# Performance work log

Hardware: AMD Instinct MI355X
Metric: run time of the kernel (lower is better)

## Reference

```python
import math
import jax, jax.numpy as jnp
from jax import lax

D_MODEL = 1024
BATCH = 16
SEQ = 256
DEPTH = 4
DEC_BATCH = 2
DEC_SEQ = 2048
PAST_LEN = 256

GRID_W = 64
N_MIXERS = 4
D_FF = 2816
CONV_W = 3
EPS = 1e-6
ROPE_BASE = 10000.0
Q_BLOCK = 128
NEG = -1e30

NA_HEADS = 16
NA_HD = 64
NA_WIN_R = 8
NA_WIN_C = 16
NA_QBLK = NA_WIN_C
NA_KCOLS = 2 * NA_WIN_C

GLA_HEADS = 4
GLA_DK = D_MODEL // 2 // GLA_HEADS
GLA_DV = D_MODEL // GLA_HEADS
GLA_HK = GLA_HEADS * GLA_DK
GLA_HV = GLA_HEADS * GLA_DV
GLA_GATE_RANK = 16
GLA_GATE_NORM = 16.0
GLA_CHUNK = 64

DIFF_HEADS = 8
DIFF_HD = D_MODEL // DIFF_HEADS // 2
DIFF_LAYER = 2
DIFF_LAMBDA_INIT = 0.8 - 0.6 * math.exp(-0.3 * DIFF_LAYER)

MLA_HEADS = 16
MLA_Q_RANK = 384
MLA_KV_RANK = 256
MLA_NOPE = 64
MLA_ROPE = 32
MLA_V = 64
MLA_QK = MLA_NOPE + MLA_ROPE


def rmsnorm(x, g):
    xf = x.astype(jnp.float32)
    y = xf * lax.rsqrt(jnp.mean(xf * xf, axis=-1, keepdims=True) + EPS)
    return (y * g.astype(jnp.float32)).astype(x.dtype)


def ada_mod(cvec, w, b):
    m = (jax.nn.silu(cvec) @ w + b)[..., None, :]
    return jnp.split(m, 6, axis=-1)


def modulate(h, shift, scale):
    return h * (1 + scale) + shift


def axial_rope_tables(n_tok, rdim):
    nf = rdim // 4
    freqs = ROPE_BASE ** (-jnp.arange(nf, dtype=jnp.float32) / nf)
    t = jnp.arange(n_tok)
    row = (t // GRID_W).astype(jnp.float32)
    col = (t % GRID_W).astype(jnp.float32)
    ang = jnp.stack([row[:, None] * freqs, col[:, None] * freqs], axis=1)
    return jnp.cos(ang), jnp.sin(ang)


def apply_rope(x, cos, sin):
    sh = x.shape
    xr = x.reshape(sh[:-1] + (2, 2, sh[-1] // 4)).astype(jnp.float32)
    x1, x2 = xr[..., 0, :], xr[..., 1, :]
    out = jnp.stack([x1 * cos - x2 * sin, x1 * sin + x2 * cos], axis=-2)
    return out.reshape(sh).astype(x.dtype)


def map_query_blocks(fn, q):
    b, h, n = q.shape[:3]
    qb = jnp.moveaxis(q.reshape((b, h, n // Q_BLOCK, Q_BLOCK) + q.shape[3:]), 2, 0)
    out = jnp.moveaxis(lax.map(fn, qb), 0, 2)
    return out.reshape(out.shape[:2] + (n,) + out.shape[4:])


def dense_attention(q, k, v, scale):
    def blk(qb):
        s = jnp.einsum('bhqd,bhkd->bhqk', qb, k).astype(jnp.float32) * scale
        p = jax.nn.softmax(s, axis=-1).astype(v.dtype)
        return jnp.einsum('bhqk,bhkd->bhqd', p, v)
    return map_query_blocks(blk, q)


def merge_heads(o, w_o):
    b, h, n, d = o.shape
    return jnp.transpose(o, (0, 2, 1, 3)).reshape(b, n, h * d) @ w_o


def conv_ffn(h, w_up, conv_w, conv_b, w_down):
    u = h @ w_up
    up = jnp.pad(u, ((0, 0), (1, 1), (0, 0)))
    u = up[:, :-2] * conv_w[0] + up[:, 1:-1] * conv_w[1] + up[:, 2:] * conv_w[2] + conv_b
    gate, val = jnp.split(u, 2, axis=-1)
    return (jax.nn.silu(gate) * val) @ w_down


def na_qkv(h, w_qkv, gq, gk):
    b, n, _ = h.shape
    qkv = jnp.transpose((h @ w_qkv).reshape(b, n, 3, NA_HEADS, NA_HD), (2, 0, 3, 1, 4))
    return rmsnorm(qkv[0], gq), rmsnorm(qkv[1], gk), qkv[2]


def na_latent(q, k, v, kc, vc, bias_table):
    b, h, n, d = q.shape
    rows = n // GRID_W
    wr = min(NA_WIN_R, rows)
    nb = GRID_W // NA_QBLK
    r = jnp.arange(rows)
    key_rows = jnp.clip(r - wr // 2, 0, rows - wr)[:, None] + jnp.arange(wr)
    c0 = jnp.arange(nb) * NA_QBLK
    key_cols = jnp.clip(c0 - NA_WIN_C // 2, 0, GRID_W - NA_KCOLS)[:, None] + jnp.arange(NA_KCOLS)
    q_cols = c0[:, None] + jnp.arange(NA_QBLK)
    win0 = jnp.clip(q_cols - NA_WIN_C // 2, 0, GRID_W - NA_WIN_C)[..., None]
    kcols_b = key_cols[:, None, :]
    valid = (kcols_b >= win0) & (kcols_b < win0 + NA_WIN_C)
    roff = key_rows - r[:, None] + NA_WIN_R - 1
    coff = jnp.clip(kcols_b - q_cols[..., None] + NA_WIN_C - 1, 0, 2 * NA_WIN_C - 2)
    bias = bias_table[:, roff[:, None, None, :, None], coff[None, :, :, None, :]].astype(jnp.float32)
    kr = key_rows[:, None, :, None]
    kcl = key_cols[None, :, None, :]
    kg = k.reshape(b, h, rows, GRID_W, d)[:, :, kr, kcl]
    vg = v.reshape(b, h, rows, GRID_W, d)[:, :, kr, kcl]
    qg = q.reshape(b, h, rows, nb, NA_QBLK, d)
    scale = d ** -0.5
    n_loc = wr * NA_KCOLS
    s_loc = jnp.einsum('bhrnqd,bhrnikd->bhrnqik', qg, kg).astype(jnp.float32) * scale + bias
    s_loc = jnp.where(valid[:, :, None, :], s_loc, NEG).reshape(b, h, rows, nb, NA_QBLK, n_loc)
    s_ctx = jnp.einsum('bhrnqd,bhld->bhrnql', qg, kc).astype(jnp.float32) * scale
    p = jax.nn.softmax(jnp.concatenate([s_loc, s_ctx], axis=-1), axis=-1).astype(v.dtype)
    o = (jnp.einsum('bhrnqk,bhrnkd->bhrnqd', p[..., :n_loc], vg.reshape(b, h, rows, nb, n_loc, d))
         + jnp.einsum('bhrnql,bhld->bhrnqd', p[..., n_loc:], vc))
    return o.reshape(b, h, n, d)


def gla_project(h, w_qkvg, w_g1, w_g2, b_g):
    b, n, _ = h.shape
    q, k, v, g = jnp.split(h @ w_qkvg, [GLA_HK, 2 * GLA_HK, 2 * GLA_HK + GLA_HV], axis=-1)
    heads = lambda x, dh: jnp.transpose(x.reshape(b, n, GLA_HEADS, dh), (0, 2, 1, 3))
    q = heads(q, GLA_DK) * (GLA_DK ** -0.5)
    k = heads(k, GLA_DK)
    v = heads(v, GLA_DV)
    lg = jnp.einsum('zbnr,zre->zbne', jnp.einsum('bnd,zdr->zbnr', h, w_g1), w_g2) + b_g[:, None, None, :]
    lg = jax.nn.log_sigmoid(lg.astype(jnp.float32)) / GLA_GATE_NORM
    lg = jnp.transpose(lg.reshape(2, b, n, GLA_HEADS, GLA_DK), (0, 1, 3, 2, 4))
    return q, k, v, g, lg


def gla_scan(q, k, v, lg, s0):
    b, h, n, _ = q.shape
    nc = n // GLA_CHUNK
    chunks = lambda x: jnp.moveaxis(x.reshape(b, h, nc, GLA_CHUNK, x.shape[-1]), 2, 0)
    lower = jnp.tril(jnp.ones((GLA_CHUNK, GLA_CHUNK), dtype=bool))[..., None]

    def step(s, inp):
        qc, kc, vc, gc = inp
        qf, kf, vf = qc.astype(jnp.float32), kc.astype(jnp.float32), vc.astype(jnp.float32)
        bcum = jnp.cumsum(gc, axis=2)
        inter = jnp.einsum('bhtk,bhkv->bhtv', qf * jnp.exp(bcum), s)
        dlt = bcum[:, :, :, None, :] - bcum[:, :, None, :, :]
        decay = jnp.where(lower, jnp.exp(jnp.minimum(dlt, 0.0)), 0.0)
        a = jnp.einsum('bhtk,bhsk,bhtsk->bhts', qf, kf, decay)
        intra = jnp.einsum('bhts,bhsv->bhtv', a, vf)
        btot = bcum[:, :, -1:, :]
        s_new = jnp.exp(btot[:, :, 0, :, None]) * s + jnp.einsum('bhsk,bhsv->bhkv', kf * jnp.exp(btot - bcum), vf)
        return s_new, inter + intra

    s_fin, o = lax.scan(step, s0.astype(jnp.float32), (chunks(q), chunks(k), chunks(v), chunks(lg)))
    o = jnp.moveaxis(o, 0, 2).reshape(b, h, n, v.shape[-1]).astype(v.dtype)
    return o, s_fin


def gla_bidir(q, k, v, lg, s_fwd, s_bwd):
    o_f, sf = gla_scan(q, k, v, lg[0], s_fwd)
    flip = lambda x: jnp.flip(x, axis=2)
    o_b, sb = gla_scan(flip(q), flip(k), flip(v), flip(lg[1]), s_bwd)
    return o_f + flip(o_b), sf, sb


def gla_out(o, g, g_norm, w_o):
    b, h, n, d = o.shape
    o = jnp.transpose(rmsnorm(o, g_norm), (0, 2, 1, 3)).reshape(b, n, h * d)
    return (o * jax.nn.silu(g)) @ w_o


def diff_qkv(h, w_qkv, gq, gk):
    b, n, _ = h.shape
    q, k, v = jnp.split(h @ w_qkv, 3, axis=-1)
    two = lambda x: jnp.transpose(x.reshape(b, n, 2, DIFF_HEADS, DIFF_HD), (0, 2, 3, 1, 4)).reshape(b, 2 * DIFF_HEADS, n, DIFF_HD)
    v = jnp.transpose(v.reshape(b, n, DIFF_HEADS, 2 * DIFF_HD), (0, 2, 1, 3))
    return rmsnorm(two(q), gq), rmsnorm(two(k), gk), v


def diff_attention(q, k, v, lam):
    scale = DIFF_HD ** -0.5

    def blk(qb):
        s = jnp.einsum('bhqd,bhkd->bhqk', qb, k).astype(jnp.float32) * scale
        p = jax.nn.softmax(s, axis=-1)
        p = p.reshape(p.shape[0], 2, DIFF_HEADS, p.shape[2], p.shape[3])
        a = (p[:, 0] - lam * p[:, 1]).astype(v.dtype)
        return jnp.einsum('bhqk,bhkd->bhqd', a, v)
    return map_query_blocks(blk, q)


def mla_queries(h, w_dq, g_qa, w_uq, g_q):
    b, n, _ = h.shape
    q = (rmsnorm(h @ w_dq, g_qa) @ w_uq).reshape(b, n, MLA_HEADS, MLA_QK)
    return rmsnorm(jnp.transpose(q, (0, 2, 1, 3)), g_q)


def mla_compress(h, w_dkv, g_kva):
    kv = h @ w_dkv
    return rmsnorm(kv[..., :MLA_KV_RANK], g_kva), kv[..., MLA_KV_RANK:]


def mla_expand(ckv, krope, w_ukv, g_k):
    b, n, _ = ckv.shape
    kv = jnp.transpose((ckv @ w_ukv).reshape(b, n, MLA_HEADS, MLA_NOPE + MLA_V), (0, 2, 1, 3))
    k = jnp.concatenate([kv[..., :MLA_NOPE], jnp.broadcast_to(krope[:, None], (b, MLA_HEADS, n, MLA_ROPE))], axis=-1)
    return rmsnorm(k, g_k), kv[..., MLA_NOPE:]


def rope_tail(x, cos, sin):
    return jnp.concatenate([x[..., :MLA_NOPE], apply_rope(x[..., MLA_NOPE:], cos, sin)], axis=-1)

# ... rest of the reference not shown
```

## Files before the change

### kernel.hip

```cpp
#include <hip/hip_runtime.h>
#include <hip/hip_cooperative_groups.h>
#include <stdint.h>
namespace cg = cooperative_groups;

typedef unsigned short bf16_t;
typedef __attribute__((ext_vector_type(8))) short bf16x8;
typedef __attribute__((ext_vector_type(4))) short bf16x4;
typedef __attribute__((ext_vector_type(16))) float f32x16;
#define DI __device__ __forceinline__
#define MFMA32(a, b, c) __builtin_amdgcn_mfma_f32_32x32x16_bf16((a), (b), (c), 0, 0, 0)

#ifndef REPMASK
#define REPMASK 0
#endif
constexpr size_t MB = 1ull << 20;
constexpr size_t W_NA_QKV = 0;
constexpr size_t W_NA_O = W_NA_QKV + 3072ull * 1024;
constexpr size_t W_GLA_QKVG = W_NA_O + 1024ull * 1024;
constexpr size_t W_GLA_O = W_GLA_QKVG + 3328ull * 1024;
constexpr size_t W_DIFF_QKV = W_GLA_O + 1024ull * 1024;
constexpr size_t W_DIFF_O = W_DIFF_QKV + 3072ull * 1024;
constexpr size_t W_MLA_DQKV = W_DIFF_O + 1024ull * 1024;
constexpr size_t W_MLA_UQ = W_MLA_DQKV + 768ull * 1024;
constexpr size_t W_MLA_UKV = W_MLA_UQ + 1536ull * 384;
// ... 271 lines not shown
#pragma unroll
    for (int a = 0; a < 2; ++a)
#pragma unroll
      for (int b = 0; b < 2; ++b)
#pragma unroll
        for (int m = 0; m < 4; ++m)
#pragma unroll
          for (int n = 0; n < 2; ++n) acc[a][b][m][n] = (f32x4){0.f, 0.f, 0.f, 0.f};
    cur = nxt; cA = nA; cB = nB; ++ui;
  }
  PG8_WAIT_V(0);
  if (wr == 0) PG8_BAR;
  PG8_BAR;
#undef PG8_SA
#undef PG8_SB
#undef PG8_STAGE
#undef PG8_LDA
#undef PG8_LDB
#undef PG8_MMA
#undef PG8_WAIT_V
#undef PG8_WAIT_L
#undef PG8_BAR
#undef PG8_SCHED
}
}

DI void gemm_store_phase(const bf16_t* A, const bf16_t* Bt, int M, int N, int K, bf16_t* C, int ldc, unsigned char* shm) {
  pg8::Gemm g; g.A = A; g.Bt = Bt; g.M = M; g.N = N; g.K = K; g.Kext = K;
  pg8::StaticOrder S; S.init(M, N, (int)gridDim.x, obid());
  pg8::EpiStore E; E.O = C; E.ldc = ldc; E.O1 = C;
  pg8::gemm_phase(( __attribute__((address_space(3))) unsigned char*)shm, g, S, E);
}
DI void gemm_store_sk_phase(const bf16_t* A, const bf16_t* Bt, int M, int N, int K, bf16_t* C, bf16_t* C1, int ldc, unsigned char* shm) {
  pg8::Gemm g; g.A = A; g.Bt = Bt; g.M = M; g.N = N; g.K = K; g.Kext = K / 2;
  pg8::SplitK2Order S; S.init(M, N, (int)gridDim.x, obid());
  pg8::EpiStore E; E.O = C; E.ldc = ldc; E.O1 = C1;
  pg8::gemm_phase(( __attribute__((address_space(3))) unsigned char*)shm, g, S, E);
}
DI void gemm_resid_phase(CPR p, const bf16_t* A, int K, const bf16_t* Bt, int l, int gate_off, bool first, bool splitk, unsigned char* shm, bool dummy = false) {
  pg8::Gemm g; g.A = A; g.Bt = Bt; g.M = 8192; g.N = 1024; g.K = K; g.Kext = splitk ? K / 2 : K;
  pg8::EpiResid E; E.xp = p.in[I_XP]; E.xs = p.in[I_XS]; E.out = p.out; E.mods_l = (const float*)(p.ws + OFF_MODS) + (size_t)l * 3 * 6144; E.gate_off = gate_off; E.first = first ? 1 : 0;
  E.p1 = (float*)(p.ws + OFF_BIG);
  if (dummy) { E.out = (float*)(p.ws + OFF_BIG) + 8388608; E.p1 = E.out; E.first = 0; }
  if (splitk) {
    pg8::SplitK2Order S; S.init(8192, 1024, (int)gridDim.x, obid());
    pg8::gemm_phase(( __attribute__((address_space(3))) unsigned char*)shm, g, S, E);
  } else {
    pg8::StaticOrder S; S.init(8192, 1024, (int)gridDim.x, obid());
    pg8::gemm_phase(( __attribute__((address_space(3))) unsigned char*)shm, g, S, E);
  }
}

DI void mods_item(CPR p, int it, char* smem) {
  const int tid = vtid();
  const int l = it / 96, n0 = (it % 96) * 64;
  float* sc = (float*)smem;
  float* red = sc + 3072;
  for (int i = tid; i < 3072; i += 256) {
    int rr = i >> 10, k = i & 1023;
    float cv = (rr == 0) ? p.in[I_CCTX][k] : p.in[I_C][(rr - 1) * 1024 + k];
    sc[i] = siluf(cv);
  }
  __syncthreads();
  const int cq = tid & 15, ks = tid >> 4;
  float a0[4] = {0, 0, 0, 0}, a1[4] = {0, 0, 0, 0}, a2[4] = {0, 0, 0, 0};
  const float* w = p.in[I_ADAW] + ((size_t)l * 1024 + ks * 64) * 6144 + n0 + cq * 4;
#pragma unroll 8
  for (int kk = 0; kk < 64; ++kk) {
    float4 w4 = *(const float4*)(w + (size_t)kk * 6144);
    int k = ks * 64 + kk;
    float s0 = sc[k], s1 = sc[1024 + k], s2 = sc[2048 + k];
    a0[0] += s0 * w4.x; a0[1] += s0 * w4.y; a0[2] += s0 * w4.z; a0[3] += s0 * w4.w;
    a1[0] += s1 * w4.x; a1[1] += s1 * w4.y; a1[2] += s1 * w4.z; a1[3] += s1 * w4.w;
    a2[0] += s2 * w4.x; a2[1] += s2 * w4.y; a2[2] += s2 * w4.z; a2[3] += s2 * w4.w;
  }
#pragma unroll
  for (int j = 0; j < 4; ++j) {
    red[(ks * 3 + 0) * 64 + cq * 4 + j] = a0[j];
    red[(ks * 3 + 1) * 64 + cq * 4 + j] = a1[j];
    red[(ks * 3 + 2) * 64 + cq * 4 + j] = a2[j];
  }
  __syncthreads();
  if (tid < 192) {
    int rr = tid >> 6, n = tid & 63;
    float s = 0.f;
#pragma unroll
    for (int k2 = 0; k2 < 16; ++k2) s += red[(k2 * 3 + rr) * 64 + n];
    float* mods = (float*)(p.ws + OFF_MODS);
    mods[(size_t)(l * 3 + rr) * 6144 + n0 + n] = s + p.in[I_ADAB][l * 6144 + n0 + n];
  }
  __syncthreads();
}

DI void conv_tile(CPR p, int t, char* smem) {
  const float* src = nullptr; size_t dsto = 0; int K = 0, N = 0, tt = -1;
  int rem = t;
#define JOB(SRC, DST, KK, NN) { int nt_ = ((KK) / 64) * (((NN) + 63) / 64); if (rem >= 0 && rem < nt_) { src = (SRC); dsto = (DST); K = (KK); N = (NN); tt = rem; } rem -= nt_; }
  JOB(p.in[I_NAQKV], W_NA_QKV, 1024, 3072)
  JOB(p.in[I_NAO], W_NA_O, 1024, 1024)
  JOB(p.in[I_GQKVG], W_GLA_QKVG, 1024, 3072)
  JOB(p.in[I_GG1], W_GLA_QKVG + 3072ull * 1024, 1024, 16)
  JOB(p.in[I_GG1] + 1024 * 16, W_GLA_QKVG + 3088ull * 1024, 1024, 16)
  JOB(p.in[I_GO], W_GLA_O, 1024, 1024)
  JOB(p.in[I_DQKV], W_DIFF_QKV, 1024, 3072)
  JOB(p.in[I_DO], W_DIFF_O, 1024, 1024)
  JOB(p.in[I_MDQ], W_MLA_DQKV, 1024, 384)
  JOB(p.in[I_MDKV], W_MLA_DQKV + 384ull * 1024, 1024, 288)
  JOB(p.in[I_MUQ], W_MLA_UQ, 384, 1536)
  JOB(p.in[I_MUKV], W_MLA_UKV, 256, 2048)
  JOB(p.in[I_MO], W_MLA_O, 1024, 1024)
  JOB(p.in[I_WUP] + 0ull * 1024 * 5632, W_UP + 0ull * 5632 * 1024, 1024, 5632)
  JOB(p.in[I_WUP] + 1ull * 1024 * 5632, W_UP + 1ull * 5632 * 1024, 1024, 5632)
  JOB(p.in[I_WUP] + 2ull * 1024 * 5632, W_UP + 2ull * 5632 * 1024, 1024, 5632)
  JOB(p.in[I_WUP] + 3ull * 1024 * 5632, W_UP + 3ull * 5632 * 1024, 1024, 5632)
  JOB(p.in[I_WDOWN] + 0ull * 2816 * 1024, W_DOWN + 0ull * 2816 * 1024, 2816, 1024)
  JOB(p.in[I_WDOWN] + 1ull * 2816 * 1024, W_DOWN + 1ull * 2816 * 1024, 2816, 1024)
  JOB(p.in[I_WDOWN] + 2ull * 2816 * 1024, W_DOWN + 2ull * 2816 * 1024, 2816, 1024)
  JOB(p.in[I_WDOWN] + 3ull * 2816 * 1024, W_DOWN + 3ull * 2816 * 1024, 2816, 1024)
#undef JOB
  if (tt < 0) return;
  const int tid = vtid();
  const int nnt = (N + 63) / 64;
  const int k0 = (tt / nnt) * 64, n0 = (tt % nnt) * 64;
  float* tl = (float*)smem;
#pragma unroll
  for (int i = 0; i < 4; ++i) {
    int id = tid + 256 * i, kr = id >> 4, c4 = id & 15;
    int n = n0 + c4 * 4;
    float4 v = make_float4(0.f, 0.f, 0.f, 0.f);
    if (n < N) v = *(const float4*)(src + (size_t)(k0 + kr) * N + n);
    tl[kr * 65 + c4 * 4 + 0] = v.x; tl[kr * 65 + c4 * 4 + 1] = v.y; tl[kr * 65 + c4 * 4 + 2] = v.z; tl[kr * 65 + c4 * 4 + 3] = v.w;
  }
  __syncthreads();
  bf16_t* dst = (bf16_t*)p.ws + dsto;
  const int n = tid & 63, kg = tid >> 6;
  if (n0 + n < N) {
#pragma unroll
    for (int g2 = 0; g2 < 2; ++g2) {
      int g = kg + 4 * g2;
      uint4 q;
      q.x = pack2(tl[(g * 8 + 0) * 65 + n], tl[(g * 8 + 1) * 65 + n]);
      q.y = pack2(tl[(g * 8 + 2) * 65 + n], tl[(g * 8 + 3) * 65 + n]);
      q.z = pack2(tl[(g * 8 + 4) * 65 + n], tl[(g * 8 + 5) * 65 + n]);
      q.w = pack2(tl[(g * 8 + 6) * 65 + n], tl[(g * 8 + 7) * 65 + n]);
      *(uint4*)(dst + (size_t)(n0 + n) * K + k0 + g * 8) = q;
    }
  }
  __syncthreads();
}
constexpr int CONV_TILES = 768 + 256 + 768 + 16 + 16 + 256 + 768 + 256 + 96 + 80 + 144 + 128 + 256 + 4 * 1408 + 4 * 704;

DI void phase0(CPR p, char* smem0) {
  char* smem = smem0 + (otid() >> 8) * 65536;
  for (int it = vbid(); it < 384 + 1024; it += nvb()) {
    if (it < 384) mods_item(p, it, smem);
    else conv_tile(p, it - 384, smem);
  }
}
DI void conv_ahead(CPR p, int l, char* smem0, int wg, int nwg) {
  char* smem = smem0 + (otid() >> 8) * 65536;
  const int vb = wg * 2 + (otid() >> 8), nv = nwg * 2;
  const int m0 = l == 0 ? 1024 : l == 1 ? 2080 : 3104, m1 = l == 0 ? 2080 : l == 1 ? 3104 : l == 2 ? 3808 : 3104;
  const int nm = m1 - m0;
  const int nmods = 0;
  const int total = nmods + 1408 + 704 + nm;
  for (int t0 = vb; t0 < total; t0 += nv) {
    if (t0 < nmods) { mods_item(p, 96 + t0, smem); continue; }
    const int t = t0 - nmods;
    int tile = t < 1408 ? 3808 + 1408 * l + t : (t < 2112 ? 9440 + 704 * l + (t - 1408) : m0 + (t - 2112));
    conv_tile(p, tile, smem);
  }
}

DI void norm_phase(CPR p, int l, int which, bool from_input, bool addp1) {
  const int lane = otid() & 63, wave = otid() >> 6;
  const float* g = p.in[which ? I_NFFN : I_NMIX] + l * 1024;
  const float* mods = (const float*)(p.ws + OFF_MODS);
  bf16_t* h = (bf16_t*)(p.ws + OFF_H);
  const int rpw = 8192 / ((int)gridDim.x * 8);
  const int row_begin = (rpw * (int)gridDim.x * 8 == 8192) ? (obid() * 8 + wave) * rpw : obid() * 8 + wave;
  const int row_end = (rpw * (int)gridDim.x * 8 == 8192) ? row_begin + rpw : 8192;
  const int row_step = (rpw * (int)gridDim.x * 8 == 8192) ? 1 : (int)gridDim.x * 8;
  for (int row = row_begin; row < row_end; row += row_step) {
    const float* x = from_input ? (row < 4096 ? p.in[I_XP] + (size_t)row * 1024 : p.in[I_XS] + (size_t)(row - 4096) * 1024) : p.out + (size_t)row * 1024;
    int mr = row < 4096 ? 0 : (row < 6144 ? 1 : 2);
    const float* md = mods + (size_t)(l * 3 + mr) * 6144 + which * 3072;
    float4 v[4];
    float ss = 0.f;
#pragma unroll
    for (int j = 0; j < 4; ++j) {
      v[j] = *(const float4*)(x + j * 256 + lane * 4);
      if (addp1) {
        const float4 q = *(const float4*)((const float*)(p.ws + OFF_BIG) + (size_t)row * 1024 + j * 256 + lane * 4);
        v[j].x += q.x; v[j].y += q.y; v[j].z += q.z; v[j].w += q.w;
        *(float4*)(p.out + (size_t)row * 1024 + j * 256 + lane * 4) = v[j];
      }
      ss += v[j].x * v[j].x + v[j].y * v[j].y + v[j].z * v[j].z + v[j].w * v[j].w;
    }
#pragma unroll
    for (int o = 32; o >= 1; o >>= 1) ss += __shfl_xor(ss, o);
    float rs = rsqrtf(ss * (1.f / 1024.f) + 1e-6f);
#pragma unroll
    for (int j = 0; j < 4; ++j) {
      int col = j * 256 + lane * 4;
      float4 gg = *(const float4*)(g + col), sh = *(const float4*)(md + col), scl = *(const float4*)(md + 1024 + col);
      float y0 = v[j].x * rs * gg.x * (1.f + scl.x) + sh.x;
      float y1 = v[j].y * rs * gg.y * (1.f + scl.y) + sh.y;
      float y2 = v[j].z * rs * gg.z * (1.f + scl.z) + sh.z;
      float y3 = v[j].w * rs * gg.w * (1.f + scl.w) + sh.w;
      uint2 q; q.x = pack2(y0, y1); q.y = pack2(y2, y3);
      *(uint2*)(h + (size_t)row * 1024 + col) = q;
    }
  }
}

DI void final_add_phase(CPR p) {
  const float* p1 = (const float*)(p.ws + OFF_BIG);
  for (int idx = gtid(); idx < 8192 * 256; idx += gthreads()) {
    float4 a = *(const float4*)(p.out + (size_t)idx * 4), b = *(const float4*)(p1 + (size_t)idx * 4);
    a.x += b.x; a.y += b.y; a.z += b.z; a.w += b.w;
    *(float4*)(p.out + (size_t)idx * 4) = a;
  }
}

DI void convgate_phase(CPR p, int l) {
  const bf16_t* u = (const bf16_t*)(p.ws + OFF_BIG);
  bf16_t* a = (bf16_t*)(p.ws + OFF_MIX);
  const float* cw = p.in[I_CONVW] + (size_t)l * 3 * 5632;
  const float* cb = p.in[I_CONVB] + (size_t)l * 5632;
  for (int idx = gtid(); idx < 1024 * 352; idx += gthreads()) {
    int rg = idx / 352, f = (idx % 352) * 8;
    int row0 = rg * 8;
    int T = row0 < 4096 ? 256 : 2048;
    int t0 = row0 < 4096 ? (row0 & 255) : ((row0 - 4096) & 2047);
    float w0g[8], w1g[8], w2g[8], bg[8], w0v[8], w1v[8], w2v[8], bv[8];
#pragma unroll
    for (int e2 = 0; e2 < 8; ++e2) {
      w0g[e2] = cw[f + e2]; w1g[e2] = cw[5632 + f + e2]; w2g[e2] = cw[2 * 5632 + f + e2]; bg[e2] = cb[f + e2];
      w0v[e2] = cw[2816 + f + e2]; w1v[e2] = cw[5632 + 2816 + f + e2]; w2v[e2] = cw[2 * 5632 + 2816 + f + e2]; bv[e2] = cb[2816 + f + e2];
    }
    const bf16_t* ur = u + (size_t)row0 * 5632 + f;
    float gp[8], vp[8], gc[8], vc[8], gn[8], vn[8];
    if (t0 > 0) { load_bf16_row<8>(ur - 5632, gp); load_bf16_row<8>(ur - 5632 + 2816, vp); }
    else {
#pragma unroll
      for (int e2 = 0; e2 < 8; ++e2) { gp[e2] = 0.f; vp[e2] = 0.f; }
    }
    load_bf16_row<8>(ur, gc); load_bf16_row<8>(ur + 2816, vc);
#pragma unroll
    for (int j = 0; j < 8; ++j) {
      if (t0 + j < T - 1) { load_bf16_row<8>(ur + (size_t)(j + 1) * 5632, gn); load_bf16_row<8>(ur + (size_t)(j + 1) * 5632 + 2816, vn); }
      else {
#pragma unroll
        for (int e2 = 0; e2 < 8; ++e2) { gn[e2] = 0.f; vn[e2] = 0.f; }
      }
      float res[8];
#pragma unroll
      for (int e2 = 0; e2 < 8; ++e2) {
        float gg = gp[e2] * w0g[e2] + gc[e2] * w1g[e2] + gn[e2] * w2g[e2] + bg[e2];
        float vv = vp[e2] * w0v[e2] + vc[e2] * w1v[e2] + vn[e2] * w2v[e2] + bv[e2];
        res[e2] = siluf(gg) * vv;
      }
      store_bf16_row<8>(a + (size_t)(row0 + j) * 2816 + f, res);
#pragma unroll
      for (int e2 = 0; e2 < 8; ++e2) { gp[e2] = gc[e2]; vp[e2] = vc[e2]; gc[e2] = gn[e2]; vc[e2] = vn[e2]; }
    }
  }
}

template <int DQK, int DV, class TileF, class ScoreF>
DI void flash_wave(const bf16_t* q0, int ntiles, float scale, TileF tilef, ScoreF scoref, f32x16 (&O)[DV / 32], float& m_run, float& l_run, int r, int hh) {
  constexpr int NK = DQK / 16, NV = DV / 32;
  bf16x8 qf[NK];
#pragma unroll
  for (int kk = 0; kk < NK; ++kk) qf[kk] = *(const bf16x8*)(q0 + (size_t)r * DQK + kk * 16 + hh * 8);
#pragma unroll
  for (int t = 0; t < NV; ++t)
#pragma unroll
    for (int i = 0; i < 16; ++i) O[t][i] = 0.f;
  m_run = 0.f;
  l_run = 0.f;
  constexpr bool PREFV = (DV <= 64);
  bf16x8 kc[NK], vc[2][NV];
  auto loadk = [&](int it, bf16x8 (&k)[NK]) {
    const bf16_t* kp; const bf16_t* vp; int vs;
    tilef(it, kp, vp, vs);
    const unsigned ko = (unsigned)r * DQK + hh * 8;
#pragma unroll
    for (int kk = 0; kk < NK; ++kk) k[kk] = *(const bf16x8*)(kp + (ko + kk * 16));
  };
  auto loadv = [&](int it, bf16x8 (&v)[2][NV]) {
    const bf16_t* kp; const bf16_t* vp; int vs;
    tilef(it, kp, vp, vs);
#pragma unroll
    for (int s2 = 0; s2 < 2; ++s2)
#pragma unroll
      for (int t = 0; t < NV; ++t) v[s2][t] = *(const bf16x8*)(vp + ((unsigned)r * (unsigned)vs + 8u * hh + (unsigned)(t * 32) * (unsigned)vs + 16u * s2));
  };
  loadk(0, kc);
  if (PREFV) loadv(0, vc);
  for (int it = 0; it < ntiles; ++it) {
    bf16x8 kn[NK], vn[2][NV];
    const int nx = min(it + 1, ntiles - 1);
    loadk(nx, kn);
    if (PREFV) loadv(nx, vn); else loadv(it, vc);
    f32x16 s;
#pragma unroll
    for (int i = 0; i < 16; ++i) s[i] = -m_run;
#pragma unroll
// ... 298 lines not shown
  }
}

constexpr size_t L1_QE = 0, L1_KE = 16 * MB, L1_KDT = 32 * MB, L1_VT = 48 * MB, L1_DTOT = 64 * MB;
constexpr size_t L1_ODIR = 8192ull * 3328 * 2;
DI void prep1_phase(CPR p, char* smem0) {
  char* smem = smem0 + (otid() >> 8) * 65536;
  const int tid = vtid();
  const bf16_t* big = (const bf16_t*)(p.ws + OFF_BIG);
  char* mix = p.ws + OFF_MIX;
  bf16_t* qe = (bf16_t*)(mix + L1_QE); bf16_t* ke = (bf16_t*)(mix + L1_KE); bf16_t* kdT = (bf16_t*)(mix + L1_KDT);
  bf16_t* vT = (bf16_t*)(mix + L1_VT); float* dtot = (float*)(mix + L1_DTOT);
  float* rr = (float*)smem;
  bf16_t* qs = (bf16_t*)(smem + 8192);
  bf16_t* ks = (bf16_t*)(smem + 8192 + 16384);
  for (int it = vbid(); it < 128 * 4; it += nvb()) {
    int ch = it >> 2, hd = it & 3;
    int grow0 = ch * 64;
    __syncthreads();
    for (int i = tid; i < 64 * 32; i += 256) rr[i] = bf2f(big[(size_t)(grow0 + (i >> 5)) * 3328 + 3072 + (i & 31)]);
#pragma unroll
    for (int j = 0; j < 4; ++j) {
      int c = tid + 256 * j, row = c >> 4, pc = c & 15;
      *(uint4*)(qs + row * 128 + pc * 8) = *(const uint4*)(big + (size_t)(grow0 + row) * 3328 + hd * 128 + pc * 8);
      *(uint4*)(ks + row * 128 + pc * 8) = *(const uint4*)(big + (size_t)(grow0 + row) * 3328 + 512 + hd * 128 + pc * 8);
    }
    __syncthreads();
    int dir = tid >> 7, k = tid & 127;
    float w2[16];
#pragma unroll
    for (int j = 0; j < 16; ++j) w2[j] = p.in[I_GG2][((size_t)dir * 16 + j) * 512 + hd * 128 + k];
    float bg = p.in[I_GBG][dir * 512 + hd * 128 + k];
    float lgv[64];
    float btot = 0.f;
#pragma unroll
    for (int t = 0; t < 64; ++t) {
      float x = bg;
      const float4* r4 = (const float4*)(rr + t * 32 + dir * 16);
#pragma unroll
      for (int j4 = 0; j4 < 4; ++j4) { float4 rv = r4[j4]; x += rv.x * w2[j4 * 4] + rv.y * w2[j4 * 4 + 1] + rv.z * w2[j4 * 4 + 2] + rv.w * w2[j4 * 4 + 3]; }
      float ls = fminf(x, 0.f) - __logf(1.f + __expf(-fabsf(x)));
      lgv[t] = ls * (1.f / 16.f);
      btot += lgv[t];
    }
    float bc = 0.f;
    size_t dbase = ((size_t)dir * 4 + hd) * 8192;
    bf16_t* kdt_row = kdT + ((((size_t)dir * 4 + hd) * 128 + ch) * 128 + k) * 64;
#pragma unroll
    for (int tt = 0; tt < 64; ++tt) {
      const int tf = tt, tb = 63 - tt;
      bc += dir ? lgv[tb] : lgv[tf];
      const int t = dir ? tb : tf;
      float qv = bf2f(qs[t * 128 + k]);
      float kv = bf2f(ks[t * 128 + k]);
      qe[(dbase + grow0 + t) * 128 + k] = f2bf(qv * 0.08838834764831845f * __expf(bc));
      ke[(dbase + grow0 + t) * 128 + k] = f2bf(kv * __expf(-bc));
      kdt_row[t] = f2bf(kv * __expf(btot - bc));
    }
    dtot[(((size_t)dir * 4 + hd) * 128 + ch) * 128 + k] = __expf(btot);
  }
  transpose_gen<false>(1024, 8192, vT, 8192, [&](int r_, int c) { return big[(size_t)r_ * 3328 + 1024 + c]; });
}

DI void scan1_phase(CPR p, char* smem0) {
  char* smem = smem0 + (otid() >> 8) * 65536;
  const int tid = vtid(), lane = tid & 63, wave = tid >> 6, r = lane & 31, hh = lane >> 5;
  char* mix = p.ws + OFF_MIX;
  const bf16_t* qe = (const bf16_t*)(mix + L1_QE); const bf16_t* ke = (const bf16_t*)(mix + L1_KE); const bf16_t* kdT = (const bf16_t*)(mix + L1_KDT);
  const bf16_t* vT = (const bf16_t*)(mix + L1_VT); const float* dtot = (const float*)(mix + L1_DTOT);
  bf16_t* odir = (bf16_t*)(p.ws + OFF_BIG + L1_ODIR);
  bf16_t* St = (bf16_t*)smem;
  bf16_t* al = (bf16_t*)(smem + 8704);
  char* vls = smem + 17920;
  float* dts = (float*)(smem + 27136);
  char* qes = smem + 28160;
  char* kes = smem + 45568;
  const int wg_ = obid(), half_ = otid() >> 8, nwg_ = (int)gridDim.x;
  const bool spread = nwg_ >= 256;
  int it0, itstep, nsync_target = 0;
  if (spread) {
    if (wg_ < 128 && half_ == 0) { it0 = wg_; itstep = 1 << 20; }
    else {
      const int lam = wg_ < 128 ? wg_ : 128 + 2 * (wg_ - 128) + half_;
      it0 = 128 + lam; itstep = 128 + 2 * (nwg_ - 128);
    }
    if (wg_ < 128) nsync_target = 1 + 3 * 32;
  } else { it0 = vbid(); itstep = nvb(); }
  int nsync_done = 0;
  for (int it = it0; it < 1152; it += itstep) {
    bool samp = it < 128;
    int q_ = samp ? it : it - 128;
    int b = q_ >> 6, hd = (q_ >> 4) & 3, dir = (q_ >> 3) & 1, vsl = q_ & 7;
    int grow0 = samp ? 4096 + b * 2048 : b * 256;
    int nc = samp ? 32 : 4;
    const int ti = wave >> 1, xi = wave & 1;
    f32x16 S;
    if (samp) {
      const float* s0 = p.in[dir ? I_SB : I_SF] + ((size_t)(b * 4 + hd) * 128) * 256;
#pragma unroll
      for (int i = 0; i < 16; ++i) S[i] = s0[(size_t)(wave * 32 + crow(i, hh)) * 256 + vsl * 32 + r];
    } else {
#pragma unroll
      for (int i = 0; i < 16; ++i) S[i] = 0.f;
    }
    auto write_St = [&]() {
#pragma unroll
      for (int ig = 0; ig < 4; ++ig) {
        uint2 q;
        q.x = pack2(S[ig * 4 + 0], S[ig * 4 + 1]);
        q.y = pack2(S[ig * 4 + 2], S[ig * 4 + 3]);
        *(uint2*)(St + r * 136 + wave * 32 + 8 * ig + 4 * hh) = q;
      }
    };
    const size_t dbase = ((size_t)dir * 4 + hd) * 8192;
    const bf16_t* vsrc = vT + ((size_t)hd * 256 + vsl * 32 + (tid >> 3)) * 8192 + (tid & 7) * 8;
    const int vdst = (tid >> 3) * 144 + (tid & 7) * 16;
    const float* dsrc = dtot + (((size_t)dir * 4 + hd) * 128) * 128 + (tid & 127);
    const bf16_t* qsrc = qe + dbase * 128 + tid * 8;
    const bf16_t* ksrc = ke + dbase * 128 + tid * 8;
    const int tdst = (tid >> 4) * 272 + (tid & 15) * 16;
    bf16x8 kd[4], kdN[4];
    uint4 vst, qst0, qst1, qst2, qst3, kst0, kst1, kst2, kst3; float dtst;
#define SC_GROW(CC) (grow0 + ((dir ? nc - 1 - (CC) : (CC)) << 6))
#define SC_LOADKD(CC, KD) do { const bf16_t* kd_p = kdT + ((((size_t)dir * 4 + hd) * 128 + (SC_GROW(CC) >> 6)) * 128 + wave * 32 + r) * 64 + hh * 8; \
      _Pragma("unroll") for (int kk = 0; kk < 4; ++kk) KD[kk] = *(const bf16x8*)(kd_p + kk * 16); } while (0)
#define SC_LOADST(CC) do { const int g_ = SC_GROW(CC); vst = *(const uint4*)(vsrc + g_); dtst = dsrc[(size_t)(g_ >> 6) * 128]; \
      const bf16_t* q_p = qsrc + (size_t)g_ * 128; const bf16_t* k_p = ksrc + (size_t)g_ * 128; \
      qst0 = *(const uint4*)(q_p); qst1 = *(const uint4*)(q_p + 2048); qst2 = *(const uint4*)(q_p + 4096); qst3 = *(const uint4*)(q_p + 6144); \
      kst0 = *(const uint4*)(k_p); kst1 = *(const uint4*)(k_p + 2048); kst2 = *(const uint4*)(k_p + 4096); kst3 = *(const uint4*)(k_p + 6144); } while (0)
#define SC_WRITEST(BUF) do { *(uint4*)(vls + (BUF) * 4608 + vdst) = vst; if (tid < 128) dts[(BUF) * 128 + tid] = dtst; \
      *(uint4*)(qes + tdst) = qst0; *(uint4*)(qes + tdst + 16 * 272) = qst1; *(uint4*)(qes + tdst + 32 * 272) = qst2; *(uint4*)(qes + tdst + 48 * 272) = qst3; \
      *(uint4*)(kes + tdst) = kst0; *(uint4*)(kes + tdst + 16 * 272) = kst1; *(uint4*)(kes + tdst + 32 * 272) = kst2; *(uint4*)(kes + tdst + 48 * 272) = kst3; } while (0)
    SC_LOADST(0);
    SC_LOADKD(0, kd);
    __syncthreads();
    write_St();
    SC_WRITEST(0);
    for (int cc = 0; cc < nc; ++cc) {
      const int ccn = min(cc + 1, nc - 1);
      const int growc = SC_GROW(cc);
      const char* vcur = vls + (cc & 1) * 4608;
      const float* dcur = dts + (cc & 1) * 128;
      SC_LOADST(ccn);
      SC_LOADKD(ccn, kdN);
      __syncthreads();
      bf16x8 qf[8];
      f32x16 acc;
#pragma unroll
      for (int i = 0; i < 16; ++i) acc[i] = 0.f;
#pragma unroll
      for (int kk = 0; kk < 8; ++kk) {
        qf[kk] = *(const bf16x8*)(qes + (ti * 32 + r) * 272 + kk * 32 + hh * 16);
        bf16x8 kf = *(const bf16x8*)(kes + (xi * 32 + r) * 272 + kk * 32 + hh * 16);
        acc = MFMA32(kf, qf[kk], acc);
      }
#pragma unroll
      for (int ig = 0; ig < 4; ++ig) {
        const int t = ti * 32 + r, s0 = xi * 32 + 8 * ig + 4 * hh;
        float e0 = acc[ig * 4 + 0], e1 = acc[ig * 4 + 1], e2 = acc[ig * 4 + 2], e3 = acc[ig * 4 + 3];
        e0 = (dir ? (s0 + 0 >= t) : (s0 + 0 <= t)) ? e0 : 0.f;
        e1 = (dir ? (s0 + 1 >= t) : (s0 + 1 <= t)) ? e1 : 0.f;
        e2 = (dir ? (s0 + 2 >= t) : (s0 + 2 <= t)) ? e2 : 0.f;
        e3 = (dir ? (s0 + 3 >= t) : (s0 + 3 <= t)) ? e3 : 0.f;
        uint2 q; q.x = pack2(e0, e1); q.y = pack2(e2, e3);
        *(uint2*)(al + t * 72 + s0) = q;
      }
      __syncthreads();
      if (xi == 0) {
#pragma unroll
        for (int i = 0; i < 16; ++i) acc[i] = 0.f;
#pragma unroll
        for (int kk = 0; kk < 8; ++kk) {
          bf16x8 sf = *(const bf16x8*)(St + r * 136 + kk * 16 + hh * 8);
          acc = MFMA32(sf, qf[kk], acc);
        }
#pragma unroll
        for (int kk = 0; kk < 4; ++kk) {
          bf16x8 af = *(const bf16x8*)(al + (ti * 32 + r) * 72 + kk * 16 + hh * 8);
          bf16x8 vf = *(const bf16x8*)(vcur + r * 144 + kk * 32 + hh * 16);
          acc = MFMA32(vf, af, acc);
        }
        bf16_t* orow = odir + ((size_t)dir * 8192 + growc + ti * 32 + r) * 1024 + hd * 256 + vsl * 32 + 4 * hh;
#pragma unroll
        for (int ig = 0; ig < 4; ++ig) {
          uint2 q; q.x = pack2(acc[ig * 4 + 0], acc[ig * 4 + 1]); q.y = pack2(acc[ig * 4 + 2], acc[ig * 4 + 3]);
          *(uint2*)(orow + 8 * ig) = q;
        }
      }
#pragma unroll
      for (int i = 0; i < 16; ++i) S[i] *= dcur[wave * 32 + crow(i, hh)];
#pragma unroll
      for (int kk = 0; kk < 4; ++kk) {
        bf16x8 vf = *(const bf16x8*)(vcur + r * 144 + kk * 32 + hh * 16);
        S = MFMA32(kd[kk], vf, S);
      }
      __syncthreads();
      write_St();
      SC_WRITEST((cc + 1) & 1);
#pragma unroll
      for (int kk = 0; kk < 4; ++kk) kd[kk] = kdN[kk];
    }
#undef SC_GROW
#undef SC_LOADKD
#undef SC_LOADST
#undef SC_WRITEST
    nsync_done += 1 + 3 * nc;
    if (!samp) {
      const int t2 = vtid(), r2 = t2 & 31, h2 = (t2 >> 5) & 1, w2 = t2 >> 6;
      float* so = p.out + (dir ? O_L1B : O_L1F) + ((size_t)(b * 4 + hd) * 128) * 256 + (size_t)(w2 * 32 + 4 * h2) * 256 + vsl * 32 + r2;
#pragma unroll
      for (int i = 0; i < 16; ++i) so[((i & 3) + 8 * (i >> 2)) * 256] = S[i];
    }
  }
  for (; nsync_done < nsync_target; ++nsync_done) __syncthreads();
}

DI void gla_out_phase(CPR p) {
  const bf16_t* big = (const bf16_t*)(p.ws + OFF_BIG);
  const bf16_t* odir = (const bf16_t*)(p.ws + OFF_BIG + L1_ODIR);
  bf16_t* o = (bf16_t*)(p.ws + OFF_O);
  const float* gn = p.in[I_GON];
  for (int idx = gtid(); idx < 8192 * 4 * 32; idx += gthreads()) {
    int sub = idx & 31, hd = (idx >> 5) & 3, row = idx >> 7;
    int col = hd * 256 + sub * 8;
    float a[8], b2[8], g[8];
    load_bf16_row<8>(odir + (size_t)row * 1024 + col, a);
    load_bf16_row<8>(odir + ((size_t)8192 + row) * 1024 + col, b2);
    load_bf16_row<8>(big + (size_t)row * 3328 + 2048 + col, g);
    float ss = 0.f;
#pragma unroll
    for (int e = 0; e < 8; ++e) { a[e] += b2[e]; ss += a[e] * a[e]; }
#pragma unroll
    for (int ofs = 16; ofs >= 1; ofs >>= 1) ss += __shfl_xor(ss, ofs);
    float rs = rsqrtf(ss * (1.f / 256.f) + 1e-6f);
#pragma unroll
    for (int e = 0; e < 8; ++e) a[e] = a[e] * rs * gn[sub * 8 + e] * siluf(g[e]);
    store_bf16_row<8>(o + (size_t)row * 1024 + col, a);
  }
}

constexpr size_t L2_QD = 0, L2_KDP = 16 * MB, L2_KDS = 24 * MB, L2_VTP = 34 * MB, L2_VTS = 42 * MB;
DI void prep2_phase(CPR p) {
  const bf16_t* big = (const bf16_t*)(p.ws + OFF_BIG);
  char* mix = p.ws + OFF_MIX;
  bf16_t* qd = (bf16_t*)(mix + L2_QD); bf16_t* kdp = (bf16_t*)(mix + L2_KDP); bf16_t* kds = (bf16_t*)(mix + L2_KDS);
  bf16_t* vtp = (bf16_t*)(mix + L2_VTP); bf16_t* vts = (bf16_t*)(mix + L2_VTS);
  for (int idx = gtid(); idx < 2 * 8192 * 16 * 8; idx += gthreads()) {
    int sub = idx & 7, hd = (idx >> 3) & 15, row = (idx >> 7) & 8191, which = idx >> 20;
    float v[8];
    load_bf16_row<8>(big + (size_t)row * 3072 + which * 1024 + hd * 64 + sub * 8, v);
    const float extra = which ? 1.f : 0.125f * 1.4426950408889634f;
    if (row >= 4096) headnorm8<true>(v, p.in[which ? I_DKN : I_DQN], sub, extra, (row - 4096) & 2047);
    else headnorm8<false>(v, p.in[which ? I_DKN : I_DQN], sub, extra, 0);
    if (!which) store_bf16_row<8>(qd + ((size_t)hd * 8192 + row) * 64 + sub * 8, v);
    else if (row < 4096) {
      store_bf16_row<8>(kdp + ((size_t)hd * 4096 + row) * 64 + sub * 8, v);
      store_f32_row<8>(p.out + O_L2K + (((size_t)(row >> 8) * 16 + hd) * 256 + (row & 255)) * 64 + sub * 8, v);
    } else {
      int b = (row - 4096) >> 11, t = (row - 4096) & 2047;
      store_bf16_row<8>(kds + (((size_t)b * 16 + hd) * 2304 + 256 + t) * 64 + sub * 8, v);
    }
  }
  for (int idx = gtid(); idx < 4096 * 128; idx += gthreads()) {
    int row = idx >> 7, c = (idx & 127) * 8;
    float v[8];
    load_bf16_row<8>(big + (size_t)row * 3072 + 2048 + c, v);
    int hd = c >> 7, d = c & 127;
    store_f32_row<8>(p.out + O_L2V + (((size_t)(row >> 8) * 8 + hd) * 256 + (row & 255)) * 128 + d, v);
  }
  transpose_gen<true, 128>(1024, 4096, vtp, (size_t)128 * 4096, [&](int r_, int c) { return big[(size_t)r_ * 3072 + 2048 + c]; }, 0);
  for (int b = 0; b < 2; ++b)
    transpose_gen<true, 128>(1024, 2048, vts + (size_t)b * 1024 * 2304, (size_t)128 * 2304, [&](int r_, int c) { return big[(size_t)(4096 + b * 2048 + r_) * 3072 + 2048 + c]; }, 256);
  const float* ck = p.in[I_C2K]; const float* cv = p.in[I_C2V];
  for (int idx = gtid(); idx < 2 * 16 * 256 * 8; idx += gthreads()) {
    int bh = idx >> 11, rem = idx & 2047;
    float v[8];
#pragma unroll
    for (int e = 0; e < 8; ++e) v[e] = ck[(size_t)idx * 8 + e];
    store_bf16_row<8>(kds + (size_t)bh * 2304 * 64 + (size_t)rem * 8, v);
  }
  transpose_gen<true, 128>(2048, 256, vts, (size_t)128 * 2304, [&](int l_, int c) { return f2bf(cv[((size_t)(c >> 7) * 256 + l_) * 128 + (c & 127)]); }, 0);
}

DI void attn2_phase(CPR p, char* smem0) {
  char* smem = smem0 + (otid() >> 8) * 65536;
  const int tid = vtid(), lane = tid & 63, wave = tid >> 6, r = lane & 31, hh = lane >> 5;
  float* xch = (float*)smem;
  float lam;
  {
    const float* dl = p.in[I_DLAM];
    float a = dl[lane] * dl[64 + lane], b2 = dl[128 + lane] * dl[192 + lane];
#pragma unroll
    for (int ofs = 32; ofs >= 1; ofs >>= 1) { a += __shfl_xor(a, ofs); b2 += __shfl_xor(b2, ofs); }
    lam = __expf(a) - __expf(b2) + 0.47071301834435835f;
  }
  const int qs = wave >> 1, comp = wave & 1;
  for (int it = vbid(); it < 1024; it += nvb()) {
    CPP pl = (CPP)__builtin_amdgcn_kernarg_segment_ptr();
    asm volatile("" : "+s"(pl));
    char* mix = pl->ws + OFF_MIX;
    const bf16_t* qd = (const bf16_t*)(mix + L2_QD); const bf16_t* kdp = (const bf16_t*)(mix + L2_KDP); const bf16_t* kds = (const bf16_t*)(mix + L2_KDS);
    const bf16_t* vtp = (const bf16_t*)(mix + L2_VTP); const bf16_t* vts = (const bf16_t*)(mix + L2_VTS);
    bf16_t* o = (bf16_t*)(pl->ws + OFF_O);
    f32x16 O[4];
    float m_run, l_run;
    int grow_q, hd;
    {
      const bf16_t *k0, *k1, *vb_; int vs_, nt_;
      if (it < 512) {
        int b = it >> 8; hd = (it >> 5) & 7; int blk = it & 31;
        grow_q = 4096 + b * 2048 + blk * 64 + qs * 32;
        k0 = kds + ((size_t)b * 16 + hd) * 2304 * 64; k1 = kds + ((size_t)b * 16 + 8 + hd) * 2304 * 64;
        vb_ = vts + ((size_t)b * 8 + hd) * 128 * 2304; vs_ = 2304; nt_ = 72;
      } else {
        int pi = it - 512;
        int b = pi >> 5; hd = (pi >> 2) & 7; int blk = pi & 3;
        grow_q = b * 256 + blk * 64 + qs * 32;
        k0 = kdp + ((size_t)hd * 4096 + b * 256) * 64; k1 = kdp + ((size_t)(8 + hd) * 4096 + b * 256) * 64;
        vb_ = vtp + (size_t)hd * 128 * 4096 + (size_t)b * 256 * 128; vs_ = 4096; nt_ = 8;
      }
      flash_block<64, 128, 2, false>(qd + ((size_t)(comp * 8 + hd) * 8192 + grow_q) * 64, nt_, 0.125f * 1.4426950408889634f, k0, k1, vb_, vs_, smem, comp, O, m_run, l_run, tid, r, hh);
    }
    float linv = 1.f / l_run;
    __syncthreads();
    if (comp == 1) {
#pragma unroll
      for (int t = 0; t < 4; ++t)
#pragma unroll
        for (int i = 0; i < 16; ++i) xch[(qs * 64 + t * 16 + i) * 64 + lane] = O[t][i] * linv;
    }
    __syncthreads();
    if (comp == 0) {
      float ss = 0.f;
#pragma unroll
      for (int t = 0; t < 4; ++t)
#pragma unroll
        for (int i = 0; i < 16; ++i) {
          float v = O[t][i] * linv - lam * xch[(qs * 64 + t * 16 + i) * 64 + lane];
          O[t][i] = v;
          ss += v * v;
        }
      ss += __shfl_xor(ss, 32);
      float rs = rsqrtf(ss * (1.f / 128.f) + 1e-6f) * 0.52928698165564165f;
      const float* gs = p.in[I_DSUB];
#pragma unroll
      for (int t = 0; t < 4; ++t)
#pragma unroll
        for (int i = 0; i < 16; ++i) O[t][i] *= rs * gs[t * 32 + crow(i, hh)];
      store_o<4>(o + (size_t)grow_q * 1024 + hd * 128, 1024, O, 1.f, r, hh);
    }
  }
}

constexpr size_t L3_QAN = 0, L3_CKVN = 6 * MB, L3_QM = 11 * MB, L3_KMP = 35 * MB, L3_KMS = 47 * MB, L3_VTP = 61 * MB, L3_VTS = 69 * MB;
constexpr size_t L3_Q1 = 8192ull * 768 * 2, L3_KV1 = L3_Q1 + 8192ull * 1536 * 2, L3_DQ2 = L3_KV1 + 8704ull * 2048 * 2;
DI void prep3a_phase(CPR p) {
  const int lane = otid() & 63, wave = otid() >> 6;
  const bf16_t* big = (const bf16_t*)(p.ws + OFF_BIG);
  char* mix = p.ws + OFF_MIX;
  bf16_t* qan = (bf16_t*)(mix + L3_QAN); bf16_t* ckvn = (bf16_t*)(mix + L3_CKVN);
  for (int row = obid() * 8 + wave; row < 8192; row += gridDim.x * 8) {
    bf16_t* br = (bf16_t*)(p.ws + OFF_BIG) + (size_t)row * 768;
    const bf16_t* br2 = (const bf16_t*)(p.ws + OFF_BIG + L3_DQ2) + (size_t)row * 768;
    float q[6], ss = 0.f;
#pragma unroll
    for (int j = 0; j < 6; ++j) { q[j] = bf2f(br[j * 64 + lane]) + bf2f(br2[j * 64 + lane]); ss += q[j] * q[j]; }
#pragma unroll
// ... 309 lines not shown
```

Measured before the change: 2.113 ms.

## Defer half of modulation work into idle GLA workgroups and transpose MFMA operand order

When the grid has at least 256 workgroups, phase0 now computes only the first 192 modulation items. The remaining 192 are handed to otherwise idle workgroups (index 128 and up) at the end of the GLA scan phase, so that work overlaps the scan instead of delaying phase0. The GLA scan MFMAs also swap their operand order, which transposes the accumulator layout. As a result, the masked score stores and the output stores become scalar per-element bf16 writes instead of packed uint2 writes. That risks more store instructions and uncoalesced global writes in exchange for a different register mapping.

```diff
diff --git a/kernel.hip b/kernel.hip
--- a/kernel.hip
+++ b/kernel.hip
@@ -447,9 +447,10 @@
 
 DI void phase0(CPR p, char* smem0) {
   char* smem = smem0 + (otid() >> 8) * 65536;
-  for (int it = vbid(); it < 384 + 1024; it += nvb()) {
-    if (it < 384) mods_item(p, it, smem);
-    else conv_tile(p, it - 384, smem);
+  const int nm0 = ((int)gridDim.x >= 256) ? 192 : 384;
+  for (int it = vbid(); it < nm0 + 1024; it += nvb()) {
+    if (it < nm0) mods_item(p, it, smem);
+    else conv_tile(p, it - nm0, smem);
   }
 }
 DI void conv_ahead(CPR p, int l, char* smem0, int wg, int nwg) {
@@ -1054,18 +1055,13 @@
       for (int kk = 0; kk < 8; ++kk) {
         qf[kk] = *(const bf16x8*)(qes + (ti * 32 + r) * 272 + kk * 32 + hh * 16);
         bf16x8 kf = *(const bf16x8*)(kes + (xi * 32 + r) * 272 + kk * 32 + hh * 16);
-        acc = MFMA32(kf, qf[kk], acc);
+        acc = MFMA32(qf[kk], kf, acc);
       }
 #pragma unroll
-      for (int ig = 0; ig < 4; ++ig) {
-        const int t = ti * 32 + r, s0 = xi * 32 + 8 * ig + 4 * hh;
-        float e0 = acc[ig * 4 + 0], e1 = acc[ig * 4 + 1], e2 = acc[ig * 4 + 2], e3 = acc[ig * 4 + 3];
-        e0 = (dir ? (s0 + 0 >= t) : (s0 + 0 <= t)) ? e0 : 0.f;
-        e1 = (dir ? (s0 + 1 >= t) : (s0 + 1 <= t)) ? e1 : 0.f;
-        e2 = (dir ? (s0 + 2 >= t) : (s0 + 2 <= t)) ? e2 : 0.f;
-        e3 = (dir ? (s0 + 3 >= t) : (s0 + 3 <= t)) ? e3 : 0.f;
-        uint2 q; q.x = pack2(e0, e1); q.y = pack2(e2, e3);
-        *(uint2*)(al + t * 72 + s0) = q;
+      for (int i = 0; i < 16; ++i) {
+        int t = ti * 32 + crow(i, hh), s = xi * 32 + r;
+        bool keep = dir ? (s >= t) : (s <= t);
+        al[t * 72 + s] = f2bf(keep ? acc[i] : 0.f);
       }
       __syncthreads();
       if (xi == 0) {
@@ -1074,20 +1070,17 @@
 #pragma unroll
         for (int kk = 0; kk < 8; ++kk) {
           bf16x8 sf = *(const bf16x8*)(St + r * 136 + kk * 16 + hh * 8);
-          acc = MFMA32(sf, qf[kk], acc);
+          acc = MFMA32(qf[kk], sf, acc);
         }
 #pragma unroll
         for (int kk = 0; kk < 4; ++kk) {
           bf16x8 af = *(const bf16x8*)(al + (ti * 32 + r) * 72 + kk * 16 + hh * 8);
           bf16x8 vf = *(const bf16x8*)(vcur + r * 144 + kk * 32 + hh * 16);
-          acc = MFMA32(vf, af, acc);
+          acc = MFMA32(af, vf, acc);
         }
-        bf16_t* orow = odir + ((size_t)dir * 8192 + growc + ti * 32 + r) * 1024 + hd * 256 + vsl * 32 + 4 * hh;
-#pragma unroll
-        for (int ig = 0; ig < 4; ++ig) {
-          uint2 q; q.x = pack2(acc[ig * 4 + 0], acc[ig * 4 + 1]); q.y = pack2(acc[ig * 4 + 2], acc[ig * 4 + 3]);
-          *(uint2*)(orow + 8 * ig) = q;
-        }
+#pragma unroll
+        for (int i = 0; i < 16; ++i)
+          odir[((size_t)dir * 8192 + growc + ti * 32 + crow(i, hh)) * 1024 + hd * 256 + vsl * 32 + r] = f2bf(acc[i]);
       }
 #pragma unroll
       for (int i = 0; i < 16; ++i) S[i] *= dcur[wave * 32 + crow(i, hh)];
@@ -1115,6 +1108,11 @@
     }
   }
   for (; nsync_done < nsync_target; ++nsync_done) __syncthreads();
+  if (spread && wg_ >= 128) {
+    __syncthreads();
+    const int lam2 = 2 * (wg_ - 128) + half_;
+    if (lam2 < 192) mods_item(p, 192 + lam2, smem);
+  }
 }
 
 DI void gla_out_phase(CPR p) {
```

New measurement: 2.106 ms. No clear change (-0.4%).
